# Performance work log

Measured on AMD Instinct MI355X. Metric: run time of the kernel, lower is better.

The kernel has to match this reference:

```python
import math
import jax, jax.numpy as jnp
from jax import lax

D_MODEL = 1024
BATCH = 16
SEQ = 4096
DEPTH = 1
DEC_BATCH = 32
DEC_SEQ = 32
PAST_LEN = 1024

CHUNK = 64
QBLOCK = 128
EPS = 1e-6
NEG_INF = -1e30

A_HEADS = 8
A_HEAD_DIM = 64
A_WIDTH = A_HEADS * A_HEAD_DIM
DECAY_LORA = 64
AAA_LORA = 64
GATE_LORA = 160
A_COLS = 3 * A_WIDTH + DECAY_LORA + AAA_LORA + GATE_LORA
GN_EPS = 64e-5
SPLIT_A = (A_WIDTH, 2 * A_WIDTH, 3 * A_WIDTH, 3 * A_WIDTH + DECAY_LORA,
           3 * A_WIDTH + DECAY_LORA + AAA_LORA)

B_HEADS = 4
B_HEAD_DIM = 64
B_VDIM = 2 * B_HEAD_DIM
B_QK_WIDTH = B_HEADS * 2 * B_HEAD_DIM
B_V_WIDTH = B_HEADS * B_VDIM
B_COLS = 2 * B_QK_WIDTH + B_V_WIDTH

GATE_COLS = 2 * D_MODEL
N_IN = A_COLS + B_COLS + GATE_COLS
SPLIT_IN = (A_COLS, A_COLS + B_QK_WIDTH, A_COLS + 2 * B_QK_WIDTH, A_COLS + B_COLS)

D_FF = ((8 * D_MODEL + 3 * 256 - 1) // (3 * 256)) * 256


def _rmsnorm(x, g):
    xf = x.astype(jnp.float32)
    xf = xf * lax.rsqrt(jnp.mean(xf * xf, axis=-1, keepdims=True) + EPS)
    return (xf * g.astype(jnp.float32)).astype(x.dtype)


def _head_layernorm(y, w, b):
    mu = jnp.mean(y, axis=-1, keepdims=True)
    var = jnp.mean(jnp.square(y - mu), axis=-1, keepdims=True)
    yn = ((y - mu) * lax.rsqrt(var + GN_EPS)).reshape(y.shape[0], y.shape[1], -1)
    return yn * w.astype(jnp.float32) + b.astype(jnp.float32)


def _wkv_scan(r, decay, k, v, kk, b, s0):
    xs = tuple(jnp.moveaxis(z.astype(jnp.float32), 1, 0) for z in (r, decay, k, v, kk, b))

    def step(s, inp):
        r_t, d_t, k_t, v_t, kk_t, b_t = inp
        sa = jnp.einsum('bhvk,bhk->bhv', s, -kk_t)
        s = (s * d_t[:, :, None, :] + sa[..., None] * b_t[:, :, None, :]
             + v_t[..., None] * k_t[:, :, None, :])
        return s, jnp.einsum('bhvk,bhk->bhv', s, r_t)

    s_fin, ys = lax.scan(step, s0.astype(jnp.float32), xs)
    return jnp.moveaxis(ys, 0, 1), s_fin


def _rwkv7(c, shift_prev, s0, mu, w0, w2, a0, a2, g2, k_k, k_a, r_k, ln_w, ln_b):
    bsz, t = c.shape[0], c.shape[1]
    prev = jnp.concatenate([shift_prev.astype(c.dtype), c[:, :-1]], axis=1)
    xs = c + (prev - c) * mu
    r, k, v, wd, ad, gd = jnp.split(xs, SPLIT_A, axis=-1)
    w = -jax.nn.softplus(-(w0 + jnp.tanh(wd) @ w2)) - 0.5
    decay = jnp.exp(-jnp.exp(w.astype(jnp.float32)))
    a = jax.nn.sigmoid(a0 + ad @ a2)
    g = jax.nn.sigmoid(gd) @ g2
    hs = lambda z: z.reshape(bsz, t, A_HEADS, A_HEAD_DIM)
    kk = hs((k * k_k).astype(jnp.float32))
    kk = kk * lax.rsqrt(jnp.maximum(jnp.sum(kk * kk, axis=-1, keepdims=True), 1e-24))
    k = k * (1.0 + (a - 1.0) * k_a)
    r4, k4, v4, a4 = hs(r), hs(k), hs(v), hs(a)
    y, s_fin = _wkv_scan(r4, hs(decay), k4, v4, kk, kk * a4, s0)
    bonus = jnp.sum(r4 * k4 * r_k, axis=-1, keepdims=True) * v4
    y = _head_layernorm(y, ln_w, ln_b) + bonus.reshape(bsz, t, A_WIDTH).astype(jnp.float32)
    return (y * g.astype(jnp.float32)).astype(c.dtype), s_fin.astype(s0.dtype), c[:, -1:]


def _diff_core(q, k, v, lam, mask):
    s = jnp.einsum('bqhnd,bkhnd->bnhqk', q, k).astype(jnp.float32) * (B_HEAD_DIM ** -0.5)
    if mask is not None:
        s = jnp.where(mask, s, NEG_INF)
    p = jax.nn.softmax(s, axis=-1)
    attn = p[:, 0] - lam * p[:, 1]
    return jnp.einsum('bhqk,bkhe->bqhe', attn.astype(v.dtype), v)


def _diff_attn_chunk_causal(q, k, v, lam):
    bsz, t = q.shape[0], q.shape[1]
    nb = t // QBLOCK
    qb = jnp.moveaxis(q.reshape(bsz, nb, QBLOCK, B_HEADS, 2, B_HEAD_DIM), 1, 0)
    key_chunk = jnp.arange(t) // CHUNK

    def one_block(args):
        q_blk, blk = args
        q_chunk = (blk * QBLOCK + jnp.arange(QBLOCK)) // CHUNK
        mask = key_chunk[None, :] <= q_chunk[:, None]
        return _diff_core(q_blk, k, v, lam, mask)

    out = lax.map(one_block, (qb, jnp.arange(nb)))
    return jnp.moveaxis(out, 0, 1).reshape(bsz, t, B_HEADS, B_VDIM)


def _layer(x, shift_prev, s0, k_past, v_past, p, lam_init):
    bsz, t = x.shape[0], x.shape[1]
    h = _rmsnorm(x, p['norm_mix_pre'])
    c = h @ p['w_in']
    c_a, q, k, v, g_in = jnp.split(c, SPLIT_IN, axis=-1)
    y_a, s_new, shift_new = _rwkv7(c_a, shift_prev, s0, p['rwkv_mu'], p['rwkv_w0'], p['rwkv_w2'],
                                   p['rwkv_a0'], p['rwkv_a2'], p['rwkv_g2'], p['rwkv_k_k'],
                                   p['rwkv_k_a'], p['rwkv_r_k'], p['rwkv_ln_w'], p['rwkv_ln_b'])
    q = q.reshape(bsz, t, B_HEADS, 2, B_HEAD_DIM)
    k = k.reshape(bsz, t, B_HEADS, 2, B_HEAD_DIM)
    v = v.reshape(bsz, t, B_HEADS, B_VDIM)
    f32 = jnp.float32
    lam = (jnp.exp(jnp.sum(p['lq1'].astype(f32) * p['lk1'].astype(f32)))
           - jnp.exp(jnp.sum(p['lq2'].astype(f32) * p['lk2'].astype(f32))) + lam_init)
    if k_past is None:
        o = _diff_attn_chunk_causal(q, k, v, lam)
    else:
        k_all = jnp.concatenate([k_past.astype(k.dtype), k], axis=1)
        v_all = jnp.concatenate([v_past.astype(v.dtype), v], axis=1)
        o = _diff_core(q, k_all, v_all, lam, None)
    o = (_rmsnorm(o, p['subln']) * (1.0 - lam_init)).reshape(bsz, t, B_V_WIDTH)
    g_a, g_b = jnp.split(jax.nn.sigmoid(g_in + p['b_gate']), 2, axis=-1)
    mix = g_a * (y_a @ p['w_out_a']) + g_b * (o @ p['w_out_b'])
    x = x + _rmsnorm(mix @ p['w_o'], p['norm_mix_post'])
    u_g, u_v = jnp.split(_rmsnorm(x, p['norm_ffn_pre']) @ p['w_ffn_in'], 2, axis=-1)
    x = x + _rmsnorm((jax.nn.silu(u_g) * u_v) @ p['w_ffn_out'], p['norm_ffn_post'])
    return x, k, v, s_new, shift_new


def _nrm(k, shape, scale):
    return jax.random.normal(k, shape, jnp.float32) * scale


def setup_inputs(seed: int = 0) -> dict:
    key = jax.random.key(seed)
    ks = jax.random.split(key, 40)
    L = DEPTH
    return {
        'x_prompt': _nrm(ks[0], (BATCH, SEQ, D_MODEL), 1.0),
        'x_sample': _nrm(ks[1], (DEC_BATCH, DEC_SEQ, D_MODEL), 1.0),
        'cache_k': _nrm(ks[2], (L, DEC_BATCH, PAST_LEN, B_HEADS, 2, B_HEAD_DIM), 1.0),
        'cache_v': _nrm(ks[3], (L, DEC_BATCH, PAST_LEN, B_HEADS, B_VDIM), 1.0),
        'state_wkv': _nrm(ks[4], (L, DEC_BATCH, A_HEADS, A_HEAD_DIM, A_HEAD_DIM), 1.0),
        'state_shift': _nrm(ks[5], (L, DEC_BATCH, 1, A_COLS), 1.0),
        'norm_mix_pre': 1.0 + _nrm(ks[6], (L, D_MODEL), 0.05),
        'norm_mix_post': 1.0 + _nrm(ks[7], (L, D_MODEL), 0.05),
        'norm_ffn_pre': 1.0 + _nrm(ks[8], (L, D_MODEL), 0.05),
        'norm_ffn_post': 1.0 + _nrm(ks[9], (L, D_MODEL), 0.05),
        'w_in': _nrm(ks[10], (L, D_MODEL, N_IN), D_MODEL ** -0.5),
        'b_gate': _nrm(ks[11], (L, GATE_COLS), 0.1),
        'rwkv_mu': jax.random.uniform(ks[12], (L, A_COLS), jnp.float32, 0.0, 1.0),
        'rwkv_w0': jax.random.uniform(ks[13], (L, A_WIDTH), jnp.float32, -6.0, -1.0),
        'rwkv_w2': _nrm(ks[14], (L, DECAY_LORA, A_WIDTH), 0.5 * DECAY_LORA ** -0.5),
        'rwkv_a0': _nrm(ks[15], (L, A_WIDTH), 0.1),
        'rwkv_a2': _nrm(ks[16], (L, AAA_LORA, A_WIDTH), AAA_LORA ** -0.5),
        'rwkv_g2': _nrm(ks[17], (L, GATE_LORA, A_WIDTH), GATE_LORA ** -0.5),
        'rwkv_k_k': 0.85 + _nrm(ks[18], (L, A_WIDTH), 0.05),
        'rwkv_k_a': 1.0 + _nrm(ks[19], (L, A_WIDTH), 0.05),
        'rwkv_r_k': _nrm(ks[20], (L, A_HEADS, A_HEAD_DIM), 0.1),
        'rwkv_ln_w': 1.0 + _nrm(ks[21], (L, A_WIDTH), 0.05),
        'rwkv_ln_b': _nrm(ks[22], (L, A_WIDTH), 0.05),
        'diff_lq1': _nrm(ks[23], (L, B_HEAD_DIM), 0.1),
        'diff_lk1': _nrm(ks[24], (L, B_HEAD_DIM), 0.1),
        'diff_lq2': _nrm(ks[25], (L, B_HEAD_DIM), 0.1),
        'diff_lk2': _nrm(ks[26], (L, B_HEAD_DIM), 0.1),
        'diff_subln': 1.0 + _nrm(ks[27], (L, B_VDIM), 0.05),
        'w_out_a': _nrm(ks[28], (L, A_WIDTH, D_MODEL), A_WIDTH ** -0.5),
        'w_out_b': _nrm(ks[29], (L, B_V_WIDTH, D_MODEL), B_V_WIDTH ** -0.5),
        'w_o': _nrm(ks[30], (L, D_MODEL, D_MODEL), D_MODEL ** -0.5),
        'w_ffn_in': _nrm(ks[31], (L, D_MODEL, 2 * D_FF), D_MODEL ** -0.5),
        'w_ffn_out': _nrm(ks[32], (L, D_FF, D_MODEL), D_FF ** -0.5),
    }


def reference(x_prompt, x_sample, cache_k, cache_v, state_wkv, state_shift,
              norm_mix_pre, norm_mix_post, norm_ffn_pre, norm_ffn_post, w_in, b_gate,
              rwkv_mu, rwkv_w0, rwkv_w2, rwkv_a0, rwkv_a2, rwkv_g2, rwkv_k_k, rwkv_k_a,
              rwkv_r_k, rwkv_ln_w, rwkv_ln_b, diff_lq1, diff_lk1, diff_lq2, diff_lk2,
              diff_subln, w_out_a, w_out_b, w_o, w_ffn_in, w_ffn_out):
    yp, ys = x_prompt, x_sample
    bsz_p = x_prompt.shape[0]
    kp_l, vp_l, sp_l, hp_l = [], [], [], []
    ks_l, vs_l, ss_l, hs_l = [], [], [], []
    for l in range(DEPTH):
        lam_init = 0.8 - 0.6 * math.exp(-0.3 * l)
        p = dict(norm_mix_pre=norm_mix_pre[l], norm_mix_post=norm_mix_post[l],
                 norm_ffn_pre=norm_ffn_pre[l], norm_ffn_post=norm_ffn_post[l],
                 w_in=w_in[l], b_gate=b_gate[l], rwkv_mu=rwkv_mu[l], rwkv_w0=rwkv_w0[l],
                 rwkv_w2=rwkv_w2[l], rwkv_a0=rwkv_a0[l], rwkv_a2=rwkv_a2[l], rwkv_g2=rwkv_g2[l],
                 rwkv_k_k=rwkv_k_k[l], rwkv_k_a=rwkv_k_a[l], rwkv_r_k=rwkv_r_k[l],
                 rwkv_ln_w=rwkv_ln_w[l], rwkv_ln_b=rwkv_ln_b[l], lq1=diff_lq1[l], lk1=diff_lk1[l],
                 lq2=diff_lq2[l], lk2=diff_lk2[l], subln=diff_subln[l], w_out_a=w_out_a[l],
                 w_out_b=w_out_b[l], w_o=w_o[l], w_ffn_in=w_ffn_in[l], w_ffn_out=w_ffn_out[l])
        shift0 = jnp.zeros((bsz_p, 1, A_COLS), x_prompt.dtype)
        s0 = jnp.zeros((bsz_p, A_HEADS, A_HEAD_DIM, A_HEAD_DIM), x_prompt.dtype)
        yp, kp, vp, sp, hp = _layer(yp, shift0, s0, None, None, p, lam_init)
        ys, kn, vn, sn, hn = _layer(ys, state_shift[l], state_wkv[l], cache_k[l], cache_v[l], p, lam_init)
        kp_l.append(kp); vp_l.append(vp); sp_l.append(sp); hp_l.append(hp)
        ks_l.append(kn); vs_l.append(vn); ss_l.append(sn); hs_l.append(hn)
    return (yp, ys, jnp.stack(kp_l), jnp.stack(vp_l), jnp.stack(sp_l), jnp.stack(hp_l),
            jnp.stack(ks_l), jnp.stack(vs_l), jnp.stack(ss_l), jnp.stack(hs_l))
```

## Files before the change

### kernel.hip

```cpp
#include <hip/hip_runtime.h>
#include <hip/hip_cooperative_groups.h>
#include <cstdio>
#include <cstdint>
namespace cg = cooperative_groups;

typedef unsigned short u16;
typedef __attribute__((ext_vector_type(8))) short bf16x8;
typedef __attribute__((ext_vector_type(4))) float f32x4;

constexpr int TP = 65536, TS = 1024, T = TP + TS;
constexpr int ACOLS = 1824;
constexpr int LKS = 1088;
constexpr int LDS_BYTES = 73728;
constexpr float EPS = 1e-6f;

constexpr size_t OFF_YS = 67108864ull, OFF_KP = 68157440ull, OFF_VP = 101711872ull, OFF_WP = 135266304ull,
                 OFF_SHP = 135790592ull, OFF_KS = 135819776ull, OFF_VS = 136344064ull, OFF_WS = 136868352ull,
                 OFF_SHS = 137916928ull;

constexpr size_t al(size_t x) { return (x + 255) & ~(size_t)255; }
constexpr size_t O_WIN = 0;
constexpr size_t O_WOA = O_WIN + al(5504ull * 1024 * 2);
constexpr size_t O_WOB = O_WOA + al(1024ull * 512 * 2);
constexpr size_t O_WO = O_WOB + al(1024ull * 512 * 2);
constexpr size_t O_WFI = O_WO + al(1024ull * 1024 * 2);
constexpr size_t O_WFO = O_WFI + al(5632ull * 1024 * 2);
constexpr size_t O_W2 = O_WFO + al(1024ull * 2816 * 2);
constexpr size_t O_A2 = O_W2 + al(512 * 64 * 2);
constexpr size_t O_G2 = O_A2 + al(512 * 64 * 2);
constexpr size_t O_RS1 = O_G2 + al(512 * 160 * 2);
constexpr size_t O_SS2 = O_RS1 + al((size_t)T * 4);
constexpr size_t O_SS4 = O_SS2 + al((size_t)T * 16 * 4);
constexpr size_t O_RS3 = O_SS4 + al((size_t)T * 16 * 4);
constexpr size_t O_RK = O_RS3 + al((size_t)T * 4);
constexpr size_t O_SCAL = O_RK + al((size_t)T * 8 * 4);
constexpr size_t O_REGA = O_SCAL + 256;
constexpr size_t O_CA = O_REGA;
constexpr size_t O_YA = O_REGA;
constexpr size_t O_OB = O_YA + al((size_t)T * 512 * 2);
constexpr size_t O_HB = O_REGA;
constexpr size_t O_REGB = O_REGA + al((size_t)(T + 48) * 1824 * 2);
constexpr size_t O_QB = O_REGB;
constexpr size_t O_KP = O_QB + al((size_t)T * 512 * 2);
constexpr size_t O_KS = O_KP + al((size_t)TP * 512 * 2);
constexpr size_t O_VTP = O_KS + al(32ull * LKS * 512 * 2);
constexpr size_t O_VTS = O_VTP + al(16ull * 512 * 4096 * 2);
constexpr size_t O_REGC = O_VTS + al(32ull * 512 * LKS * 2);
constexpr size_t O_GATE = O_REGB;
static_assert(O_GATE + (size_t)T * 2048 * 2 <= O_REGC, "gate overlaps region C");
constexpr size_t O_SI = O_REGC;
constexpr size_t O_G = O_SI + al((size_t)T * 8 * 384 * 2);
constexpr size_t O_XB = O_REGC;
constexpr size_t O_MIX = O_REGC;
constexpr size_t O_M2 = O_MIX + al((size_t)T * 1024 * 2);
constexpr size_t O_X1B = O_M2 + al((size_t)T * 1024 * 2);
constexpr size_t O_FB = O_REGC;
constexpr size_t WS_END = O_G + al((size_t)T * 512 * 2);
static_assert(O_HB + (size_t)T * 2816 * 2 <= O_REGC, "hb overlaps region C");
static_assert(O_X1B + (size_t)T * 1024 * 2 <= WS_END, "x1b beyond end");
static_assert(WS_END <= 1073741824ull, "workspace too large");

struct Params {
    const float *x_prompt, *x_sample, *cache_k, *cache_v, *state_wkv, *state_shift;
    const float *n_mix_pre, *n_mix_post, *n_ffn_pre, *n_ffn_post, *w_in, *b_gate;
    const float *mu, *w0, *w2, *a0, *a2, *g2, *k_k, *k_a, *r_k, *ln_w, *ln_b;
    const float *lq1, *lk1, *lq2, *lk2, *subln, *w_out_a, *w_out_b, *w_o, *w_ffn_in, *w_ffn_out;
    float* out;
    unsigned char* ws;
    int ph_lo, ph_hi;
};

__device__ __forceinline__ u16 f2bf(float f) {
    unsigned u = __float_as_uint(f);
    u += 0x7fffu + ((u >> 16) & 1u);
    return (u16)(u >> 16);
}
__device__ __forceinline__ unsigned pk2(float a, float b) { return (unsigned)f2bf(a) | ((unsigned)f2bf(b) << 16); }
__device__ __forceinline__ float bflo(unsigned u) { return __uint_as_float(u << 16); }
__device__ __forceinline__ float bfhi(unsigned u) { return __uint_as_float(u & 0xffff0000u); }
__device__ __forceinline__ uint2 pk4(float a, float b, float c, float d) { return make_uint2(pk2(a, b), pk2(c, d)); }
__device__ __forceinline__ float sigmoidf_(float x) { return 1.f / (1.f + __expf(-x)); }

template <int CTRL>
__device__ __forceinline__ float dppf(float x) {
    return __int_as_float(__builtin_amdgcn_update_dpp(0, __float_as_int(x), CTRL, 0xF, 0xF, true));
}
__device__ __forceinline__ float red8(float x) {
    x += dppf<0xB1>(x);
    x += dppf<0x4E>(x);
    x += dppf<0x141>(x);
    return x;
}
__device__ __forceinline__ float red16(float x) {
    x = red8(x);
    x += dppf<0x140>(x);
    return x;
}
__device__ __forceinline__ float red_g(float x) {
    x += __shfl_xor(x, 16);
    x += __shfl_xor(x, 32);
    return x;
}
__device__ __forceinline__ float wave_sum(float x) {
    x = red16(x);
    return red_g(x);
}
__device__ __forceinline__ bf16x8 as_frag(uint4 v) {
    union { uint4 u; bf16x8 f; } c;
    c.u = v;
    return c.f;
}
#define MFMA(a, b, c) __builtin_amdgcn_mfma_f32_16x16x32_bf16((a), (b), (c), 0, 0, 0)

constexpr int LDT = 72;
constexpr int STG = 128 * LDT;
__device__ __forceinline__ void gemm_loop(const u16* __restrict__ A, int lda, const u16* __restrict__ B, int ldb,
                                          int nkt, u16* smem, f32x4 (&acc)[4][4]) {
    const int tid = threadIdx.x, lane = tid & 63, wid = tid >> 6, wm = wid >> 1, wn = wid & 1, l16 = lane & 15, g = lane >> 4;
// ... 280 lines not shown
            const float rs = rs1[m];
            const bool isP = m < TP;
            int seq, tt;
            if (isP) { seq = m >> 12; tt = m & 4095; }
            else { const int ms = m - TP; seq = 16 + (ms >> 5); tt = ms & 31; }
            const size_t carow = (size_t)m + seq + 1;
            const bool last = isP ? (tt == 4095) : (tt == 31);
#pragma unroll
            for (int nt = 0; nt < 4; ++nt) {
                const int n = n0 + wn * 64 + nt * 16 + g * 4;
                if (n >= 3360) continue;
                f32x4 v = acc[nt][mt];
                v[0] *= rs; v[1] *= rs; v[2] *= rs; v[3] *= rs;
                if (n < 1824) {
                    *(uint2*)(cA + carow * ACOLS + n) = pk4(v[0], v[1], v[2], v[3]);
                    if (last) {
                        float* so = isP ? out + OFF_SHP + (size_t)seq * ACOLS + n : out + OFF_SHS + (size_t)(seq - 16) * ACOLS + n;
                        *(float4*)so = make_float4(v[0], v[1], v[2], v[3]);
                    }
                } else if (n < 2336) {
                    *(uint2*)(qb + (size_t)m * 512 + (n - 1824)) = pk4(v[0], v[1], v[2], v[3]);
                } else if (n < 2848) {
                    const int c = n - 2336;
                    if (isP) {
                        *(uint2*)(kP + (size_t)m * 512 + c) = pk4(v[0], v[1], v[2], v[3]);
                        *(float4*)(out + OFF_KP + (size_t)m * 512 + c) = make_float4(v[0], v[1], v[2], v[3]);
                    } else {
                        *(uint2*)(kS + ((size_t)(seq - 16) * LKS + 1024 + tt) * 512 + c) = pk4(v[0], v[1], v[2], v[3]);
                        *(float4*)(out + OFF_KS + (size_t)(m - TP) * 512 + c) = make_float4(v[0], v[1], v[2], v[3]);
                    }
                } else {
                    const int c = n - 2848;
                    if (isP) {
                        *(float4*)(out + OFF_VP + (size_t)m * 512 + c) = make_float4(v[0], v[1], v[2], v[3]);
                        u16* d = vtP + ((size_t)seq * 512 + c) * 4096 + tt;
                        d[0] = f2bf(v[0]); d[4096] = f2bf(v[1]); d[2 * 4096] = f2bf(v[2]); d[3 * 4096] = f2bf(v[3]);
                    } else {
                        *(float4*)(out + OFF_VS + (size_t)(m - TP) * 512 + c) = make_float4(v[0], v[1], v[2], v[3]);
                        u16* d = vtS + ((size_t)(seq - 16) * 512 + c) * LKS + 1024 + tt;
                        d[0] = f2bf(v[0]); d[LKS] = f2bf(v[1]); d[2 * LKS] = f2bf(v[2]); d[3 * LKS] = f2bf(v[3]);
                    }
                }
            }
        }
    }
}

__device__ __forceinline__ void lerp8(const u16* cur, const u16* prv, const float* mu, int col, float (&xs)[8]) {
    const uint4 cu = *(const uint4*)(cur + col);
    const uint4 pv = *(const uint4*)(prv + col);
    const float4 m0 = *(const float4*)(mu + col);
    const float4 m1 = *(const float4*)(mu + col + 4);
    const unsigned cw[4] = {cu.x, cu.y, cu.z, cu.w}, pw[4] = {pv.x, pv.y, pv.z, pv.w};
    const float mm[8] = {m0.x, m0.y, m0.z, m0.w, m1.x, m1.y, m1.z, m1.w};
#pragma unroll
    for (int i = 0; i < 4; ++i) {
        const float c0 = bflo(cw[i]), c1 = bfhi(cw[i]), p0 = bflo(pw[i]), p1 = bfhi(pw[i]);
        xs[2 * i] = c0 + (p0 - c0) * mm[2 * i];
        xs[2 * i + 1] = c1 + (p1 - c1) * mm[2 * i + 1];
    }
}
__device__ __forceinline__ void lerp4(const u16* cur, const u16* prv, const float* mu, int col, float (&xs)[4]) {
    const uint2 cu = *(const uint2*)(cur + col);
    const uint2 pv = *(const uint2*)(prv + col);
    const float4 m0 = *(const float4*)(mu + col);
    float c0 = bflo(cu.x), c1 = bfhi(cu.x), c2 = bflo(cu.y), c3 = bfhi(cu.y);
    xs[0] = c0 + (bflo(pv.x) - c0) * m0.x;
    xs[1] = c1 + (bfhi(pv.x) - c1) * m0.y;
    xs[2] = c2 + (bflo(pv.y) - c2) * m0.z;
    xs[3] = c3 + (bfhi(pv.y) - c3) * m0.w;
}
__device__ __forceinline__ bf16x8 packfrag(const float (&v)[8]) {
    return as_frag(make_uint4(pk2(v[0], v[1]), pk2(v[2], v[3]), pk2(v[4], v[5]), pk2(v[6], v[7])));
}

__device__ __forceinline__ void phase2(const Params& p) {
    unsigned char* ws = p.ws;
    const u16* cA = (const u16*)(ws + O_CA);
    const u16* w2t = (const u16*)(ws + O_W2);
    const u16* a2t = (const u16*)(ws + O_A2);
    const u16* g2t = (const u16*)(ws + O_G2);
    u16* SI = (u16*)(ws + O_SI);
    u16* Gb = (u16*)(ws + O_G);
    float* rk = (float*)(ws + O_RK);
    const int tid = threadIdx.x, lane = tid & 63, wid = tid >> 6, l16 = lane & 15, g = lane >> 4;
    for (int u = blockIdx.x; u < T / 64; u += gridDim.x) {
        const int mw = u * 64 + wid * 16;
        const int m = mw + l16;
        const bool isP = mw < TP;
        int seq, tt;
        if (isP) { seq = m >> 12; tt = m & 4095; }
        else { const int ms = m - TP; seq = 16 + (ms >> 5); tt = ms & 31; }
        const u16* cur = cA + ((size_t)m + seq + 1) * ACOLS;
        const u16* prv = cur - ACOLS;
        bf16x8 xw[2], xa[2], xg[5];
#pragma unroll
        for (int s = 0; s < 9; ++s) {
            float xs[8];
            lerp8(cur, prv, p.mu, 1536 + s * 32 + g * 8, xs);
            if (s < 2) {
#pragma unroll
                for (int i = 0; i < 8; ++i) xs[i] = 1.f - 2.f / (__expf(2.f * xs[i]) + 1.f);
                xw[s] = packfrag(xs);
            } else if (s < 4) {
                xa[s - 2] = packfrag(xs);
            } else {
#pragma unroll
                for (int i = 0; i < 8; ++i) xs[i] = sigmoidf_(xs[i]);
                xg[s - 4] = packfrag(xs);
            }
        }
        for (int h = 0; h < 8; ++h) {
            float kkr[16], av[16];
            float ssq = 0.f, rkacc = 0.f;
            const size_t sirow = isP ? ((size_t)(seq * 8 + h) * 4096 + tt) : ((size_t)128 * 4096 + (size_t)((seq - 16) * 8 + h) * 32 + tt);
            u16* sib = SI + sirow * 384;
#pragma unroll
            for (int nt = 0; nt < 4; ++nt) {
                const int wrow = h * 64 + nt * 16 + l16;
                f32x4 accw = {0.f, 0.f, 0.f, 0.f}, acca = accw, accg = accw;
#pragma unroll
                for (int s = 0; s < 2; ++s) {
                    accw = MFMA(*(const bf16x8*)(w2t + wrow * 64 + s * 32 + g * 8), xw[s], accw);
                    acca = MFMA(*(const bf16x8*)(a2t + wrow * 64 + s * 32 + g * 8), xa[s], acca);
                }
#pragma unroll
                for (int s = 0; s < 5; ++s) accg = MFMA(*(const bf16x8*)(g2t + wrow * 160 + s * 32 + g * 8), xg[s], accg);
                const int ch = h * 64 + nt * 16 + g * 4;
                float xr[4], xk[4], xv[4];
                lerp4(cur, prv, p.mu, ch, xr);
                lerp4(cur, prv, p.mu, 512 + ch, xk);
                lerp4(cur, prv, p.mu, 1024 + ch, xv);
                const float4 w0 = *(const float4*)(p.w0 + ch), a0 = *(const float4*)(p.a0 + ch), kk4 = *(const float4*)(p.k_k + ch),
                             ka4 = *(const float4*)(p.k_a + ch), rk4 = *(const float4*)(p.r_k + ch);
                const float w0a[4] = {w0.x, w0.y, w0.z, w0.w}, a0a[4] = {a0.x, a0.y, a0.z, a0.w}, kka[4] = {kk4.x, kk4.y, kk4.z, kk4.w},
                            kaa[4] = {ka4.x, ka4.y, ka4.z, ka4.w}, rka[4] = {rk4.x, rk4.y, rk4.z, rk4.w};
                float ev[4], kp[4];
#pragma unroll
                for (int r = 0; r < 4; ++r) {
                    const float z = -(w0a[r] + accw[r]);
                    const float sp = (z > 20.f) ? z : __logf(1.f + __expf(z));
                    ev[r] = __expf(-sp - 0.5f);
                    const float a = sigmoidf_(a0a[r] + acca[r]);
                    const float kraw = xk[r] * kka[r];
                    ssq += kraw * kraw;
                    kp[r] = xk[r] * (1.f + (a - 1.f) * kaa[r]);
                    rkacc += xr[r] * kp[r] * rka[r];
                    kkr[nt * 4 + r] = kraw;
                    av[nt * 4 + r] = a;
                }
                const int co = nt * 16 + g * 4;
                *(uint2*)(sib + 0 * 64 + co) = pk4(xr[0], xr[1], xr[2], xr[3]);
                *(uint2*)(sib + 1 * 64 + co) = pk4(ev[0], ev[1], ev[2], ev[3]);
                *(uint2*)(sib + 2 * 64 + co) = pk4(kp[0], kp[1], kp[2], kp[3]);
                *(uint2*)(sib + 3 * 64 + co) = pk4(xv[0], xv[1], xv[2], xv[3]);
                *(uint2*)(Gb + (size_t)m * 512 + ch) = pk4(accg[0], accg[1], accg[2], accg[3]);
            }
            ssq = red_g(ssq);
            rkacc = red_g(rkacc);
            const float inv = rsqrtf(fmaxf(ssq, 1e-24f));
#pragma unroll
            for (int nt = 0; nt < 4; ++nt) {
                const int co = nt * 16 + g * 4;
                float k0 = kkr[nt * 4 + 0] * inv, k1 = kkr[nt * 4 + 1] * inv, k2 = kkr[nt * 4 + 2] * inv, k3 = kkr[nt * 4 + 3] * inv;
                *(uint2*)(sib + 4 * 64 + co) = pk4(k0, k1, k2, k3);
                *(uint2*)(sib + 5 * 64 + co) = pk4(k0 * av[nt * 4 + 0], k1 * av[nt * 4 + 1], k2 * av[nt * 4 + 2], k3 * av[nt * 4 + 3]);
            }
            if (g == 0) rk[(size_t)m * 8 + h] = rkacc;
        }
    }
}

__device__ __forceinline__ void scan_item(const Params& p, const u16* __restrict__ si, int nch, const float* __restrict__ s0, float* __restrict__ sout,
                          size_t m0, int h, unsigned char* smem) {
    float* inb = (float*)smem;
    float* ybuf = (float*)(smem + 49152);
    unsigned char* ws = p.ws;
    const u16* Gb = (const u16*)(ws + O_G);
    const float* rk = (const float*)(ws + O_RK);
    u16* ya = (u16*)(ws + O_YA);
    const int tid = threadIdx.x;
    const int vp = tid >> 3, kq = tid & 7;
    float S0[8], S1[8];
    if (s0) {
        const float4 a = *(const float4*)(s0 + (vp * 2) * 64 + kq * 8), b = *(const float4*)(s0 + (vp * 2) * 64 + kq * 8 + 4);
        const float4 c = *(const float4*)(s0 + (vp * 2 + 1) * 64 + kq * 8), d = *(const float4*)(s0 + (vp * 2 + 1) * 64 + kq * 8 + 4);
        S0[0] = a.x; S0[1] = a.y; S0[2] = a.z; S0[3] = a.w; S0[4] = b.x; S0[5] = b.y; S0[6] = b.z; S0[7] = b.w;
        S1[0] = c.x; S1[1] = c.y; S1[2] = c.z; S1[3] = c.w; S1[4] = d.x; S1[5] = d.y; S1[6] = d.z; S1[7] = d.w;
    } else {
#pragma unroll
        for (int j = 0; j < 8; ++j) { S0[j] = 0.f; S1[j] = 0.f; }
    }
    uint4 st0, st1, st2;
    st0 = *(const uint4*)(si + (size_t)(0 * 256 + tid) * 8);
    st1 = *(const uint4*)(si + (size_t)(1 * 256 + tid) * 8);
    st2 = *(const uint4*)(si + (size_t)(2 * 256 + tid) * 8);
#define S_WRITE1(sv, i, buf)                                                                                          \
    {                                                                                                                 \
        const int idx = (i) * 256 + tid;                                                                              \
        const int vec = (idx % 48) >> 3;                                                                              \
        float v[8] = {bflo(sv.x), bfhi(sv.x), bflo(sv.y), bfhi(sv.y), bflo(sv.z), bfhi(sv.z), bflo(sv.w), bfhi(sv.w)}; \
        if (vec == 1) {                                                                                               \
            _Pragma("unroll") for (int k = 0; k < 8; ++k) v[k] = __expf(-v[k]);                                       \
        }                                                                                                             \
        float* d = inb + (buf) * 6144 + idx * 8;                                                                      \
        *(float4*)d = make_float4(v[0], v[1], v[2], v[3]);                                                            \
        *(float4*)(d + 4) = make_float4(v[4], v[5], v[6], v[7]);                                                      \
    }
#define stage_write(buf) S_WRITE1(st0, 0, buf) S_WRITE1(st1, 1, buf) S_WRITE1(st2, 2, buf)
    stage_write(0)
    __syncthreads();
    for (int c = 0; c < nch; ++c) {
        const int buf = c & 1;
        if (c + 1 < nch) {
            const u16* sn = si + (size_t)(c + 1) * 6144 + (size_t)tid * 8;
            st0 = *(const uint4*)(sn);
            st1 = *(const uint4*)(sn + 2048);
            st2 = *(const uint4*)(sn + 4096);
        }
        const float* cb = inb + buf * 6144;
#pragma unroll 2
        for (int tt = 0; tt < 16; ++tt) {
            const float* base = cb + tt * 384;
            float kk[8], dd[8], bb[8], kv[8], rr[8];
#define LD8(dst, off)                                                      \
    {                                                                      \
        const float4 q0 = *(const float4*)(base + (off) + kq * 8);         \
        const float4 q1 = *(const float4*)(base + (off) + kq * 8 + 4);     \
        dst[0] = q0.x; dst[1] = q0.y; dst[2] = q0.z; dst[3] = q0.w;        \
        dst[4] = q1.x; dst[5] = q1.y; dst[6] = q1.z; dst[7] = q1.w;        \
    }
            LD8(kk, 256) LD8(dd, 64) LD8(bb, 320) LD8(kv, 128) LD8(rr, 0)
            const float2 vv = *(const float2*)(base + 192 + vp * 2);
            float sa0 = 0.f, sa1 = 0.f;
#pragma unroll
            for (int j = 0; j < 8; ++j) { sa0 += S0[j] * kk[j]; sa1 += S1[j] * kk[j]; }
            sa0 = -red8(sa0);
            sa1 = -red8(sa1);
            float y0 = 0.f, y1 = 0.f;
#pragma unroll
            for (int j = 0; j < 8; ++j) {
                S0[j] = S0[j] * dd[j] + (sa0 * bb[j] + vv.x * kv[j]);
                S1[j] = S1[j] * dd[j] + (sa1 * bb[j] + vv.y * kv[j]);
                y0 += S0[j] * rr[j];
                y1 += S1[j] * rr[j];
            }
            y0 = red8(y0);
            y1 = red8(y1);
            if (kq == 0) *(float2*)(ybuf + tt * 64 + vp * 2) = make_float2(y0, y1);
        }
        __syncthreads();
        {
            const int tt = tid >> 4, cq = (tid & 15) * 4;
            const float4 y = *(const float4*)(ybuf + tt * 64 + cq);
            const float mean = red16(y.x + y.y + y.z + y.w) * (1.f / 64.f);
            const float d0 = y.x - mean, d1 = y.y - mean, d2 = y.z - mean, d3 = y.w - mean;
            const float var = red16(d0 * d0 + d1 * d1 + d2 * d2 + d3 * d3) * (1.f / 64.f);
            const float rstd = rsqrtf(var + 64e-5f);
            const size_t m = m0 + (size_t)c * 16 + tt;
            const float rkv = rk[m * 8 + h];
            const float4 v4 = *(const float4*)(cb + tt * 384 + 192 + cq);
            const uint2 gg = *(const uint2*)(Gb + m * 512 + h * 64 + cq);
            const float4 lw = *(const float4*)(p.ln_w + h * 64 + cq), lb = *(const float4*)(p.ln_b + h * 64 + cq);
            const float o0 = (d0 * rstd * lw.x + lb.x + rkv * v4.x) * bflo(gg.x);
            const float o1 = (d1 * rstd * lw.y + lb.y + rkv * v4.y) * bfhi(gg.x);
            const float o2 = (d2 * rstd * lw.z + lb.z + rkv * v4.z) * bflo(gg.y);
            const float o3 = (d3 * rstd * lw.w + lb.w + rkv * v4.w) * bfhi(gg.y);
            *(uint2*)(ya + m * 512 + h * 64 + cq) = pk4(o0, o1, o2, o3);
        }
        if (c + 1 < nch) { stage_write(buf ^ 1) }
        __syncthreads();
    }
    {
        float* d0 = sout + (vp * 2) * 64 + kq * 8;
        float* d1 = sout + (vp * 2 + 1) * 64 + kq * 8;
        *(float4*)d0 = make_float4(S0[0], S0[1], S0[2], S0[3]);
        *(float4*)(d0 + 4) = make_float4(S0[4], S0[5], S0[6], S0[7]);
        *(float4*)d1 = make_float4(S1[0], S1[1], S1[2], S1[3]);
        *(float4*)(d1 + 4) = make_float4(S1[4], S1[5], S1[6], S1[7]);
    }
}

constexpr int KLD = 136, VLD = 72;
__device__ __forceinline__ void attn_item(const u16* __restrict__ Q, int nq, const u16* __restrict__ K, const u16* __restrict__ Vt, int ldv, int nkt,
                          int lastvalid, u16* __restrict__ O, float lam, const float* __restrict__ subln, unsigned char* smem) {
    u16* sK = (u16*)smem;
    u16* sV = (u16*)(smem + 2 * 64 * KLD * 2);
    float* ex = (float*)smem;
    const int tid = threadIdx.x, lane = tid & 63, wid = tid >> 6, l16 = lane & 15, g = lane >> 4;
    const int n = wid >> 1, qh = wid & 1;
    const bool active = (qh * 32) < nq;
    bf16x8 qf[2][2];
#pragma unroll
    for (int qt = 0; qt < 2; ++qt)
#pragma unroll
        for (int s = 0; s < 2; ++s) {
            const int row = qh * 32 + qt * 16 + l16;
            uint4 v = make_uint4(0, 0, 0, 0);
            if (row < nq) v = *(const uint4*)(Q + (size_t)row * 512 + n * 64 + s * 32 + g * 8);
            qf[qt][s] = as_frag(v);
        }
    f32x4 o[2][8];
#pragma unroll
    for (int qt = 0; qt < 2; ++qt)
#pragma unroll
        for (int et = 0; et < 8; ++et) o[qt][et] = (f32x4){0.f, 0.f, 0.f, 0.f};
    float mrow[2] = {-1e30f, -1e30f}, lrow[2] = {0.f, 0.f};
    uint4 kr0, kr1, kr2, kr3, vr0, vr1, vr2, vr3;
    const int krow = tid >> 4, kch = (tid & 15) * 8;
    const int vrow = tid >> 3, vch = (tid & 7) * 8;
    const u16* kp_ = K + (size_t)krow * 512 + kch;
    const u16* vp_ = Vt + (size_t)vrow * ldv + vch;
#define A_LOAD(key0)                                                      \
    kr0 = *(const uint4*)(kp_ + (size_t)((key0) + 0) * 512);              \
    kr1 = *(const uint4*)(kp_ + (size_t)((key0) + 16) * 512);             \
    kr2 = *(const uint4*)(kp_ + (size_t)((key0) + 32) * 512);             \
    kr3 = *(const uint4*)(kp_ + (size_t)((key0) + 48) * 512);             \
    vr0 = *(const uint4*)(vp_ + (key0));                                  \
    vr1 = *(const uint4*)(vp_ + (size_t)32 * ldv + (key0));               \
    vr2 = *(const uint4*)(vp_ + (size_t)64 * ldv + (key0));               \
    vr3 = *(const uint4*)(vp_ + (size_t)96 * ldv + (key0));
#define A_STORE(nb)                                                       \
    *(uint4*)(sK + (nb) * 64 * KLD + (krow + 0) * KLD + kch) = kr0;       \
    *(uint4*)(sK + (nb) * 64 * KLD + (krow + 16) * KLD + kch) = kr1;      \
    *(uint4*)(sK + (nb) * 64 * KLD + (krow + 32) * KLD + kch) = kr2;      \
    *(uint4*)(sK + (nb) * 64 * KLD + (krow + 48) * KLD + kch) = kr3;      \
    *(uint4*)(sV + (nb) * 128 * VLD + (vrow + 0) * VLD + vch) = vr0;      \
    *(uint4*)(sV + (nb) * 128 * VLD + (vrow + 32) * VLD + vch) = vr1;     \
    *(uint4*)(sV + (nb) * 128 * VLD + (vrow + 64) * VLD + vch) = vr2;     \
    *(uint4*)(sV + (nb) * 128 * VLD + (vrow + 96) * VLD + vch) = vr3;
    A_LOAD(0)
    A_STORE(0)
    __syncthreads();
    constexpr float SC = 0.125f * 1.4426950408889634f;
    for (int kt = 0; kt < nkt; ++kt) {
        const int buf = kt & 1;
        if (kt + 1 < nkt) { A_LOAD((kt + 1) * 64) }
        __builtin_amdgcn_sched_barrier(0);
        if (active) {
            const int valid = (kt == nkt - 1) ? lastvalid : 64;
            const u16* cK = sK + buf * 64 * KLD + l16 * KLD + n * 64 + g * 8;
            const u16* cV = sV + buf * 128 * VLD + l16 * VLD + g * 4;
            f32x4 s[4][2];
#pragma unroll
            for (int k16 = 0; k16 < 4; ++k16) {
                const bf16x8 kf0 = *(const bf16x8*)(cK + k16 * 16 * KLD);
                const bf16x8 kf1 = *(const bf16x8*)(cK + k16 * 16 * KLD + 32);
#pragma unroll
                for (int qt = 0; qt < 2; ++qt) {
                    f32x4 z = {0.f, 0.f, 0.f, 0.f};
                    z = MFMA(kf0, qf[qt][0], z);
                    s[k16][qt] = MFMA(kf1, qf[qt][1], z);
                }
            }
            bf16x8 pf[2][2];
#pragma unroll
            for (int qt = 0; qt < 2; ++qt) {
                float mx = -1e30f;
#pragma unroll
                for (int k16 = 0; k16 < 4; ++k16)
#pragma unroll
                    for (int r = 0; r < 4; ++r) {
                        float v = s[k16][qt][r] * SC;
                        if (k16 * 16 >= valid) v = -1e30f;
                        s[k16][qt][r] = v;
                        mx = fmaxf(mx, v);
                    }
                mx = fmaxf(mx, __shfl_xor(mx, 16));
                mx = fmaxf(mx, __shfl_xor(mx, 32));
                const float mnew = fmaxf(mrow[qt], mx);
                const float alpha = exp2f(mrow[qt] - mnew);
                mrow[qt] = mnew;
                float psum = 0.f;
#pragma unroll
                for (int k16 = 0; k16 < 4; ++k16)
#pragma unroll
                    for (int r = 0; r < 4; ++r) {
                        const float pv = exp2f(s[k16][qt][r] - mnew);
                        s[k16][qt][r] = pv;
                        psum += pv;
                    }
                lrow[qt] = lrow[qt] * alpha + psum;
#pragma unroll
                for (int et = 0; et < 8; ++et) {
                    o[qt][et][0] *= alpha; o[qt][et][1] *= alpha; o[qt][et][2] *= alpha; o[qt][et][3] *= alpha;
                }
#pragma unroll
                for (int kb = 0; kb < 2; ++kb)
                    pf[qt][kb] = as_frag(make_uint4(pk2(s[2 * kb][qt][0], s[2 * kb][qt][1]), pk2(s[2 * kb][qt][2], s[2 * kb][qt][3]),
                                                    pk2(s[2 * kb + 1][qt][0], s[2 * kb + 1][qt][1]), pk2(s[2 * kb + 1][qt][2], s[2 * kb + 1][qt][3])));
            }
#pragma unroll
            for (int et = 0; et < 8; ++et)
#pragma unroll
                for (int kb = 0; kb < 2; ++kb) {
                    const uint2 lo = *(const uint2*)(cV + et * 16 * VLD + kb * 32);
                    const uint2 hi = *(const uint2*)(cV + et * 16 * VLD + kb * 32 + 16);
                    const bf16x8 vf = as_frag(make_uint4(lo.x, lo.y, hi.x, hi.y));
#pragma unroll
                    for (int qt = 0; qt < 2; ++qt) o[qt][et] = MFMA(vf, pf[qt][kb], o[qt][et]);
                }
        }
        __builtin_amdgcn_sched_barrier(0);
        if (kt + 1 < nkt) { A_STORE(buf ^ 1) }
        __syncthreads();
    }
    float inv[2];
#pragma unroll
    for (int qt = 0; qt < 2; ++qt) {
        const float l = red_g(lrow[qt]);
        inv[qt] = 1.f / fmaxf(l, 1e-30f);
    }
    if (active && n == 1) {
#pragma unroll
        for (int qt = 0; qt < 2; ++qt)
#pragma unroll
            for (int et = 0; et < 8; ++et) {
                const f32x4 v = o[qt][et];
                *(float4*)(ex + (qh * 32 + qt * 16 + l16) * 132 + et * 16 + g * 4) =
                    make_float4(v[0] * inv[qt], v[1] * inv[qt], v[2] * inv[qt], v[3] * inv[qt]);
            }
    }
    __syncthreads();
    if (active && n == 0) {
#pragma unroll
        for (int qt = 0; qt < 2; ++qt) {
            const int row = qh * 32 + qt * 16 + l16;
            float ss = 0.f;
#pragma unroll
            for (int et = 0; et < 8; ++et) {
                const float4 o2 = *(const float4*)(ex + row * 132 + et * 16 + g * 4);
                f32x4 v = o[qt][et];
                v[0] = v[0] * inv[qt] - lam * o2.x;
                v[1] = v[1] * inv[qt] - lam * o2.y;
                v[2] = v[2] * inv[qt] - lam * o2.z;
                v[3] = v[3] * inv[qt] - lam * o2.w;
                o[qt][et] = v;
                ss += v[0] * v[0] + v[1] * v[1] + v[2] * v[2] + v[3] * v[3];
            }
            ss = red_g(ss);
            const float rn = rsqrtf(ss * (1.f / 128.f) + EPS) * 0.8f;
            if (row < nq) {
#pragma unroll
                for (int et = 0; et < 8; ++et) {
                    const float4 sl = *(const float4*)(subln + et * 16 + g * 4);
                    const f32x4 v = o[qt][et];
                    *(uint2*)(O + (size_t)row * 512 + et * 16 + g * 4) = pk4(v[0] * rn * sl.x, v[1] * rn * sl.y, v[2] * rn * sl.z, v[3] * rn * sl.w);
                }
            }
        }
    }
    __syncthreads();
}

__device__ __forceinline__ void phase3(const Params& p, unsigned char* smem) {
    unsigned char* ws = p.ws;
    int* s_item = (int*)(smem + LDS_BYTES - 16);
    unsigned* ctr = (unsigned*)(ws + O_SCAL) + 1;
    const float lam = ((const float*)(ws + O_SCAL))[0];
    const u16* SI = (const u16*)(ws + O_SI);
    const u16* qb = (const u16*)(ws + O_QB);
    const u16* kP = (const u16*)(ws + O_KP);
    const u16* kS = (const u16*)(ws + O_KS);
    const u16* vtP = (const u16*)(ws + O_VTP);
    const u16* vtS = (const u16*)(ws + O_VTS);
    u16* ob = (u16*)(ws + O_OB);
    constexpr int NITEMS = 128 + 4096 + 128 + 256;
    int stage = 0;
    for (;;) {
        if (threadIdx.x == 0) {
            int it;
            if (stage == 0) it = (blockIdx.x < 128) ? (int)blockIdx.x : ((blockIdx.x < 384) ? (int)blockIdx.x - 128 + (128 + 4096 + 128) : -1);
            else {
                const int x = blockIdx.x & 7;
                const int i = (int)atomicAdd(ctr + 16 + x, 1u);
                if (i < 512) it = 128 + (((i >> 3) << 6) | (x + 8 * (i & 7)));
                else if (i < 528) it = 128 + 4096 + (x + 8 * (i - 512));
                else it = 1 << 30;
            }
            *s_item = it;
        }
        __syncthreads();
        const int item = *s_item;
        __syncthreads();
        if (item >= NITEMS) break;
        if (item < 0) {
        } else if (item < 128 || item >= 128 + 4096 + 128) {
            const u16* si; int nch; const float* s0; float* sout; size_t m0; int h;
            if (item < 128) {
                h = item & 7;
                si = SI + (size_t)item * 4096 * 384; nch = 256; s0 = nullptr;
                sout = p.out + OFF_WP + (size_t)item * 4096; m0 = (size_t)(item >> 3) * 4096;
            } else {
                const int idx = item - (128 + 4096 + 128);
                h = idx & 7;
                si = SI + ((size_t)128 * 4096 + (size_t)idx * 32) * 384; nch = 2; s0 = p.state_wkv + (size_t)idx * 4096;
                sout = p.out + OFF_WS + (size_t)idx * 4096; m0 = (size_t)TP + (size_t)(idx >> 3) * 32;
            }
            scan_item(p, si, nch, s0, sout, m0, h, smem);
        } else {
            const u16 *Q, *K, *Vt; u16* O; int nq, ldv, nkt, lastvalid;
            if (item < 128 + 4096) {
                const int idx = item - 128;
                const int c = 63 - (idx >> 6), bh = idx & 63, b = bh >> 2, h = bh & 3;
                const size_t m0 = (size_t)b * 4096 + (size_t)c * 64;
                Q = qb + m0 * 512 + h * 128; nq = 64; K = kP + (size_t)b * 4096 * 512 + h * 128;
                Vt = vtP + ((size_t)b * 512 + h * 128) * 4096; ldv = 4096; nkt = c + 1; lastvalid = 64; O = ob + m0 * 512 + h * 128;
            } else {
                const int idx = item - (128 + 4096);
                const int b = idx >> 2, h = idx & 3;
                const size_t m0 = (size_t)TP + (size_t)b * 32;
                Q = qb + m0 * 512 + h * 128; nq = 32; K = kS + (size_t)b * LKS * 512 + h * 128;
                Vt = vtS + ((size_t)b * 512 + h * 128) * LKS; ldv = LKS; nkt = 17; lastvalid = 32; O = ob + m0 * 512 + h * 128;
            }
            attn_item(Q, nq, K, Vt, ldv, nkt, lastvalid, O, lam, p.subln, smem);
        }
        if (stage == 0) {
            asm volatile("s_waitcnt vmcnt(0) lgkmcnt(0)" ::: "memory");
            cg::this_grid().sync();
            stage = 1;
        }
    }
}

__device__ __forceinline__ void phase4g(const Params& p, unsigned char* smem) {
    unsigned char* ws = p.ws;
    const u16* Wg = (const u16*)(ws + O_WIN) + (size_t)3360 * 1024;
    const float* rs1 = (const float*)(ws + O_RS1);
    u16* gate = (u16*)(ws + O_GATE);
    const int tid = threadIdx.x, lane = tid & 63, wid = tid >> 6, wm = wid >> 1, wn = wid & 1, l16 = lane & 15, g = lane >> 4;
    constexpr int NT = 16;
    for (int t = blockIdx.x; t < 520 * NT; t += gridDim.x) {
        int mtile, ntile;
        tile_map(t, NT, mtile, ntile);
        const int m0 = mtile * 128, n0 = ntile * 128;
        const float* xs = (m0 < TP) ? p.x_prompt + (size_t)m0 * 1024 : p.x_sample + (size_t)(m0 - TP) * 1024;
        f32x4 acc[4][4];
        zero_acc(acc);
        gemm_loop_xf32(xs, Wg + (size_t)n0 * 1024, 1024, 16, (u16*)smem, acc);
#pragma unroll
        for (int mt = 0; mt < 4; ++mt) {
            const int m = m0 + wm * 64 + mt * 16 + l16;
            const float rs = rs1[m];
#pragma unroll
            for (int nt = 0; nt < 4; ++nt) {
                const int n = n0 + wn * 64 + nt * 16 + g * 4;
                const float4 bg = *(const float4*)(p.b_gate + n);
                const f32x4 v = acc[nt][mt];
                *(uint2*)(gate + (size_t)m * 2048 + n) =
                    pk4(sigmoidf_(v[0] * rs + bg.x), sigmoidf_(v[1] * rs + bg.y), sigmoidf_(v[2] * rs + bg.z), sigmoidf_(v[3] * rs + bg.w));
            }
        }
    }
}

__device__ __forceinline__ void phase4(const Params& p, unsigned char* smem) {
    unsigned char* ws = p.ws;
    const u16* ya = (const u16*)(ws + O_YA);
    const u16* ob = (const u16*)(ws + O_OB);
    const u16* Wa = (const u16*)(ws + O_WOA);
    const u16* Wb = (const u16*)(ws + O_WOB);
    const u16* gate = (const u16*)(ws + O_GATE);
    u16* mix = (u16*)(ws + O_MIX);
    const int tid = threadIdx.x, lane = tid & 63, wid = tid >> 6, wm = wid >> 1, wn = wid & 1, l16 = lane & 15, g = lane >> 4;
    constexpr int NT = 8;
    for (int t = blockIdx.x; t < 520 * NT; t += gridDim.x) {
// ... 219 lines not shown
```

Measured before the change: 7.669 ms.

## Reformulate RWKV-7 scan output read with pre-decay state and packed fp32 FMAs

```diff
diff --git a/kernel.hip b/kernel.hip
--- a/kernel.hip
+++ b/kernel.hip
@@ -33,7 +33,7 @@
 constexpr size_t O_SS4 = O_SS2 + al((size_t)T * 16 * 4);
 constexpr size_t O_RS3 = O_SS4 + al((size_t)T * 16 * 4);
 constexpr size_t O_RK = O_RS3 + al((size_t)T * 4);
-constexpr size_t O_SCAL = O_RK + al((size_t)T * 8 * 4);
+constexpr size_t O_SCAL = O_RK + al((size_t)T * 8 * 16);
 constexpr size_t O_REGA = O_SCAL + 256;
 constexpr size_t O_CA = O_REGA;
 constexpr size_t O_YA = O_REGA;
@@ -480,7 +480,7 @@
     const u16* g2t = (const u16*)(ws + O_G2);
     u16* SI = (u16*)(ws + O_SI);
     u16* Gb = (u16*)(ws + O_G);
-    float* rk = (float*)(ws + O_RK);
+    float4* rk4 = (float4*)(ws + O_RK);
     const int tid = threadIdx.x, lane = tid & 63, wid = tid >> 6, l16 = lane & 15, g = lane >> 4;
     for (int u = blockIdx.x; u < T / 64; u += gridDim.x) {
         const int mw = u * 64 + wid * 16;
@@ -510,7 +510,7 @@
         }
         for (int h = 0; h < 8; ++h) {
             float kkr[16], av[16];
-            float ssq = 0.f, rkacc = 0.f;
+            float ssq = 0.f, rkacc = 0.f, bracc = 0.f, kracc = 0.f;
             const size_t sirow = isP ? ((size_t)(seq * 8 + h) * 4096 + tt) : ((size_t)128 * 4096 + (size_t)((seq - 16) * 8 + h) * 32 + tt);
             u16* sib = SI + sirow * 384;
 #pragma unroll
@@ -533,7 +533,7 @@
                              ka4 = *(const float4*)(p.k_a + ch), rk4 = *(const float4*)(p.r_k + ch);
                 const float w0a[4] = {w0.x, w0.y, w0.z, w0.w}, a0a[4] = {a0.x, a0.y, a0.z, a0.w}, kka[4] = {kk4.x, kk4.y, kk4.z, kk4.w},
                             kaa[4] = {ka4.x, ka4.y, ka4.z, ka4.w}, rka[4] = {rk4.x, rk4.y, rk4.z, rk4.w};
-                float ev[4], kp[4];
+                float ev[4], kp[4], dr[4];
 #pragma unroll
                 for (int r = 0; r < 4; ++r) {
                     const float z = -(w0a[r] + accw[r]);
@@ -544,11 +544,14 @@
                     ssq += kraw * kraw;
                     kp[r] = xk[r] * (1.f + (a - 1.f) * kaa[r]);
                     rkacc += xr[r] * kp[r] * rka[r];
+                    kracc += xr[r] * kp[r];
+                    bracc += kraw * a * xr[r];
+                    dr[r] = xr[r] * __expf(-ev[r]);
                     kkr[nt * 4 + r] = kraw;
                     av[nt * 4 + r] = a;
                 }
                 const int co = nt * 16 + g * 4;
-                *(uint2*)(sib + 0 * 64 + co) = pk4(xr[0], xr[1], xr[2], xr[3]);
+                *(uint2*)(sib + 0 * 64 + co) = pk4(dr[0], dr[1], dr[2], dr[3]);
                 *(uint2*)(sib + 1 * 64 + co) = pk4(ev[0], ev[1], ev[2], ev[3]);
                 *(uint2*)(sib + 2 * 64 + co) = pk4(kp[0], kp[1], kp[2], kp[3]);
                 *(uint2*)(sib + 3 * 64 + co) = pk4(xv[0], xv[1], xv[2], xv[3]);
@@ -556,6 +559,8 @@
             }
             ssq = red_g(ssq);
             rkacc = red_g(rkacc);
+            bracc = red_g(bracc);
+            kracc = red_g(kracc);
             const float inv = rsqrtf(fmaxf(ssq, 1e-24f));
 #pragma unroll
             for (int nt = 0; nt < 4; ++nt) {
@@ -564,35 +569,39 @@
                 *(uint2*)(sib + 4 * 64 + co) = pk4(k0, k1, k2, k3);
                 *(uint2*)(sib + 5 * 64 + co) = pk4(k0 * av[nt * 4 + 0], k1 * av[nt * 4 + 1], k2 * av[nt * 4 + 2], k3 * av[nt * 4 + 3]);
             }
-            if (g == 0) rk[(size_t)m * 8 + h] = rkacc;
-        }
-    }
-}
-
+            if (g == 0) rk4[(size_t)m * 8 + h] = make_float4(rkacc, bracc * inv, kracc, 0.f);
+        }
+    }
+}
+
+typedef float v2f __attribute__((ext_vector_type(2)));
 __device__ __forceinline__ void scan_item(const Params& p, const u16* __restrict__ si, int nch, const float* __restrict__ s0, float* __restrict__ sout,
                           size_t m0, int h, unsigned char* smem) {
     float* inb = (float*)smem;
     float* ybuf = (float*)(smem + 49152);
+    float* scal = (float*)(smem + 53248);
     unsigned char* ws = p.ws;
     const u16* Gb = (const u16*)(ws + O_G);
-    const float* rk = (const float*)(ws + O_RK);
+    const float4* rk4 = (const float4*)(ws + O_RK);
     u16* ya = (u16*)(ws + O_YA);
     const int tid = threadIdx.x;
     const int vp = tid >> 3, kq = tid & 7;
-    float S0[8], S1[8];
+    v2f S0[4], S1[4];
     if (s0) {
         const float4 a = *(const float4*)(s0 + (vp * 2) * 64 + kq * 8), b = *(const float4*)(s0 + (vp * 2) * 64 + kq * 8 + 4);
         const float4 c = *(const float4*)(s0 + (vp * 2 + 1) * 64 + kq * 8), d = *(const float4*)(s0 + (vp * 2 + 1) * 64 + kq * 8 + 4);
-        S0[0] = a.x; S0[1] = a.y; S0[2] = a.z; S0[3] = a.w; S0[4] = b.x; S0[5] = b.y; S0[6] = b.z; S0[7] = b.w;
-        S1[0] = c.x; S1[1] = c.y; S1[2] = c.z; S1[3] = c.w; S1[4] = d.x; S1[5] = d.y; S1[6] = d.z; S1[7] = d.w;
+        S0[0] = (v2f){a.x, a.y}; S0[1] = (v2f){a.z, a.w}; S0[2] = (v2f){b.x, b.y}; S0[3] = (v2f){b.z, b.w};
+        S1[0] = (v2f){c.x, c.y}; S1[1] = (v2f){c.z, c.w}; S1[2] = (v2f){d.x, d.y}; S1[3] = (v2f){d.z, d.w};
     } else {
 #pragma unroll
-        for (int j = 0; j < 8; ++j) { S0[j] = 0.f; S1[j] = 0.f; }
+        for (int j = 0; j < 4; ++j) { S0[j] = (v2f){0.f, 0.f}; S1[j] = (v2f){0.f, 0.f}; }
     }
     uint4 st0, st1, st2;
+    float4 sq = make_float4(0.f, 0.f, 0.f, 0.f);
     st0 = *(const uint4*)(si + (size_t)(0 * 256 + tid) * 8);
     st1 = *(const uint4*)(si + (size_t)(1 * 256 + tid) * 8);
     st2 = *(const uint4*)(si + (size_t)(2 * 256 + tid) * 8);
+    if (tid < 16) sq = rk4[(m0 + tid) * 8 + h];
 #define S_WRITE1(sv, i, buf)                                                                                          \
     {                                                                                                                 \
         const int idx = (i) * 256 + tid;                                                                              \
@@ -605,7 +614,7 @@
         *(float4*)d = make_float4(v[0], v[1], v[2], v[3]);                                                            \
         *(float4*)(d + 4) = make_float4(v[4], v[5], v[6], v[7]);                                                      \
     }
-#define stage_write(buf) S_WRITE1(st0, 0, buf) S_WRITE1(st1, 1, buf) S_WRITE1(st2, 2, buf)
+#define stage_write(buf) S_WRITE1(st0, 0, buf) S_WRITE1(st1, 1, buf) S_WRITE1(st2, 2, buf) if (tid < 16) *(float4*)(scal + (buf) * 64 + tid * 4) = sq;
     stage_write(0)
     __syncthreads();
     for (int c = 0; c < nch; ++c) {
@@ -615,37 +624,48 @@
             st0 = *(const uint4*)(sn);
             st1 = *(const uint4*)(sn + 2048);
             st2 = *(const uint4*)(sn + 4096);
+            if (tid < 16) sq = rk4[(m0 + (size_t)(c + 1) * 16 + tid) * 8 + h];
         }
         const float* cb = inb + buf * 6144;
+        const float* cs = scal + buf * 64;
 #pragma unroll 2
         for (int tt = 0; tt < 16; ++tt) {
             const float* base = cb + tt * 384;
-            float kk[8], dd[8], bb[8], kv[8], rr[8];
+            v2f kk[4], dr[4], dd[4], bb[4], kv[4];
 #define LD8(dst, off)                                                      \
     {                                                                      \
         const float4 q0 = *(const float4*)(base + (off) + kq * 8);         \
         const float4 q1 = *(const float4*)(base + (off) + kq * 8 + 4);     \
-        dst[0] = q0.x; dst[1] = q0.y; dst[2] = q0.z; dst[3] = q0.w;        \
-        dst[4] = q1.x; dst[5] = q1.y; dst[6] = q1.z; dst[7] = q1.w;        \
-    }
-            LD8(kk, 256) LD8(dd, 64) LD8(bb, 320) LD8(kv, 128) LD8(rr, 0)
+        dst[0] = (v2f){q0.x, q0.y}; dst[1] = (v2f){q0.z, q0.w};            \
+        dst[2] = (v2f){q1.x, q1.y}; dst[3] = (v2f){q1.z, q1.w};            \
+    }
+            LD8(kk, 256) LD8(dr, 0) LD8(dd, 64) LD8(bb, 320) LD8(kv, 128)
             const float2 vv = *(const float2*)(base + 192 + vp * 2);
-            float sa0 = 0.f, sa1 = 0.f;
-#pragma unroll
-            for (int j = 0; j < 8; ++j) { sa0 += S0[j] * kk[j]; sa1 += S1[j] * kk[j]; }
+            const float2 brkr = *(const float2*)(cs + tt * 4 + 1);
+            v2f a0 = (v2f){0.f, 0.f}, a1 = a0, q0 = a0, q1 = a0;
+#pragma unroll
+            for (int j = 0; j < 4; ++j) {
+                a0 = __builtin_elementwise_fma(S0[j], kk[j], a0);
+                a1 = __builtin_elementwise_fma(S1[j], kk[j], a1);
+                q0 = __builtin_elementwise_fma(S0[j], dr[j], q0);
+                q1 = __builtin_elementwise_fma(S1[j], dr[j], q1);
+            }
+            float sa0 = a0.x + a0.y, sa1 = a1.x + a1.y, pp0 = q0.x + q0.y, pp1 = q1.x + q1.y;
             sa0 = -red8(sa0);
             sa1 = -red8(sa1);
-            float y0 = 0.f, y1 = 0.f;
-#pragma unroll
-            for (int j = 0; j < 8; ++j) {
-                S0[j] = S0[j] * dd[j] + (sa0 * bb[j] + vv.x * kv[j]);
-                S1[j] = S1[j] * dd[j] + (sa1 * bb[j] + vv.y * kv[j]);
-                y0 += S0[j] * rr[j];
-                y1 += S1[j] * rr[j];
-            }
-            y0 = red8(y0);
-            y1 = red8(y1);
+            pp0 = red8(pp0);
+            pp1 = red8(pp1);
+            const float y0 = pp0 + sa0 * brkr.x + vv.x * brkr.y;
+            const float y1 = pp1 + sa1 * brkr.x + vv.y * brkr.y;
             if (kq == 0) *(float2*)(ybuf + tt * 64 + vp * 2) = make_float2(y0, y1);
+            const v2f sa0v = (v2f){sa0, sa0}, sa1v = (v2f){sa1, sa1}, v0v = (v2f){vv.x, vv.x}, v1v = (v2f){vv.y, vv.y};
+#pragma unroll
+            for (int j = 0; j < 4; ++j) {
+                const v2f t0 = __builtin_elementwise_fma(v0v, kv[j], sa0v * bb[j]);
+                const v2f t1 = __builtin_elementwise_fma(v1v, kv[j], sa1v * bb[j]);
+                S0[j] = __builtin_elementwise_fma(S0[j], dd[j], t0);
+                S1[j] = __builtin_elementwise_fma(S1[j], dd[j], t1);
+            }
         }
         __syncthreads();
         {
@@ -656,7 +676,7 @@
             const float var = red16(d0 * d0 + d1 * d1 + d2 * d2 + d3 * d3) * (1.f / 64.f);
             const float rstd = rsqrtf(var + 64e-5f);
             const size_t m = m0 + (size_t)c * 16 + tt;
-            const float rkv = rk[m * 8 + h];
+            const float rkv = cs[tt * 4];
             const float4 v4 = *(const float4*)(cb + tt * 384 + 192 + cq);
             const uint2 gg = *(const uint2*)(Gb + m * 512 + h * 64 + cq);
             const float4 lw = *(const float4*)(p.ln_w + h * 64 + cq), lb = *(const float4*)(p.ln_b + h * 64 + cq);
@@ -672,10 +692,10 @@
     {
         float* d0 = sout + (vp * 2) * 64 + kq * 8;
         float* d1 = sout + (vp * 2 + 1) * 64 + kq * 8;
-        *(float4*)d0 = make_float4(S0[0], S0[1], S0[2], S0[3]);
-        *(float4*)(d0 + 4) = make_float4(S0[4], S0[5], S0[6], S0[7]);
-        *(float4*)d1 = make_float4(S1[0], S1[1], S1[2], S1[3]);
-        *(float4*)(d1 + 4) = make_float4(S1[4], S1[5], S1[6], S1[7]);
+        *(float4*)d0 = make_float4(S0[0].x, S0[0].y, S0[1].x, S0[1].y);
+        *(float4*)(d0 + 4) = make_float4(S0[2].x, S0[2].y, S0[3].x, S0[3].y);
+        *(float4*)d1 = make_float4(S1[0].x, S1[0].y, S1[1].x, S1[1].y);
+        *(float4*)(d1 + 4) = make_float4(S1[2].x, S1[2].y, S1[3].x, S1[3].y);
     }
 }
 
@@ -695,7 +715,7 @@
         for (int s = 0; s < 2; ++s) {
             const int row = qh * 32 + qt * 16 + l16;
             uint4 v = make_uint4(0, 0, 0, 0);
-            if (row < nq) v = *(const uint4*)(Q + (size_t)row * 512 + n * 64 + s * 32 + g * 8);
+            if (row < nq) v = *(const uint4*)(Q + (row * 512 + n * 64 + s * 32 + g * 8));
             qf[qt][s] = as_frag(v);
         }
     f32x4 o[2][8];
@@ -707,17 +727,17 @@
     uint4 kr0, kr1, kr2, kr3, vr0, vr1, vr2, vr3;
     const int krow = tid >> 4, kch = (tid & 15) * 8;
     const int vrow = tid >> 3, vch = (tid & 7) * 8;
-    const u16* kp_ = K + (size_t)krow * 512 + kch;
-    const u16* vp_ = Vt + (size_t)vrow * ldv + vch;
+    const int ko_ = krow * 512 + kch;
+    const int vo_ = vrow * ldv + vch;
 #define A_LOAD(key0)                                                      \
-    kr0 = *(const uint4*)(kp_ + (size_t)((key0) + 0) * 512);              \
-    kr1 = *(const uint4*)(kp_ + (size_t)((key0) + 16) * 512);             \
-    kr2 = *(const uint4*)(kp_ + (size_t)((key0) + 32) * 512);             \
-    kr3 = *(const uint4*)(kp_ + (size_t)((key0) + 48) * 512);             \
-    vr0 = *(const uint4*)(vp_ + (key0));                                  \
-    vr1 = *(const uint4*)(vp_ + (size_t)32 * ldv + (key0));               \
-    vr2 = *(const uint4*)(vp_ + (size_t)64 * ldv + (key0));               \
-    vr3 = *(const uint4*)(vp_ + (size_t)96 * ldv + (key0));
+    kr0 = *(const uint4*)(K + (ko_ + ((key0) + 0) * 512));                \
+    kr1 = *(const uint4*)(K + (ko_ + ((key0) + 16) * 512));               \
+    kr2 = *(const uint4*)(K + (ko_ + ((key0) + 32) * 512));               \
+    kr3 = *(const uint4*)(K + (ko_ + ((key0) + 48) * 512));               \
+    vr0 = *(const uint4*)(Vt + (vo_ + (key0)));                           \
+    vr1 = *(const uint4*)(Vt + (vo_ + 32 * ldv + (key0)));                \
+    vr2 = *(const uint4*)(Vt + (vo_ + 64 * ldv + (key0)));                \
+    vr3 = *(const uint4*)(Vt + (vo_ + 96 * ldv + (key0)));
 #define A_STORE(nb)                                                       \
     *(uint4*)(sK + (nb) * 64 * KLD + (krow + 0) * KLD + kch) = kr0;       \
     *(uint4*)(sK + (nb) * 64 * KLD + (krow + 16) * KLD + kch) = kr1;      \
@@ -843,7 +863,7 @@
                 for (int et = 0; et < 8; ++et) {
                     const float4 sl = *(const float4*)(subln + et * 16 + g * 4);
                     const f32x4 v = o[qt][et];
-                    *(uint2*)(O + (size_t)row * 512 + et * 16 + g * 4) = pk4(v[0] * rn * sl.x, v[1] * rn * sl.y, v[2] * rn * sl.z, v[3] * rn * sl.w);
+                    *(uint2*)(O + (row * 512 + et * 16 + g * 4)) = pk4(v[0] * rn * sl.x, v[1] * rn * sl.y, v[2] * rn * sl.z, v[3] * rn * sl.w);
                 }
             }
         }
@@ -879,7 +899,7 @@
             *s_item = it;
         }
         __syncthreads();
-        const int item = *s_item;
+        const int item = __builtin_amdgcn_readfirstlane(*s_item);
         __syncthreads();
         if (item >= NITEMS) break;
         if (item < 0) {
```

Result: no change. 7.577 ms (-1.2%).
